# Kernel tuning notes

Measured on AMD Instinct MI355X. Metric: run time of the kernel, lower is better.

## Reference

```python
"""Hybrid bidirectional encoder layer with Hymba-style parallel head groups.

Per layer: x -> RMSNorm -> one combined input projection whose output columns are split into
(a) 2-D neighbourhood attention heads over the (ROWS x GRID_W) token grid and
(b) bidirectional RWKV-7 time-mixing heads (forward and backward scans summed).
The group outputs are concatenated, sent through one output projection and added to the
residual; then RMSNorm -> SwiGLU FFN -> residual. A final RMSNorm closes the trunk.
The same parameter arrays process two request batches.

Inputs:  x_prompt (BATCH, SEQ, D_MODEL), x_sample (DEC_BATCH, DEC_SEQ, D_MODEL), weights.
Outputs: (y_prompt (BATCH, SEQ, D_MODEL), y_sample (DEC_BATCH, DEC_SEQ, D_MODEL)).
"""
import jax
import jax.numpy as jnp
from jax import lax

D_MODEL = 2048
BATCH = 4
SEQ = 8192
DEPTH = 1
DEC_BATCH = 1
DEC_SEQ = 16384

GRID_W = 64
HEAD_DIM = 64
ATT_WIDTH = D_MODEL // 2
RWKV_WIDTH = D_MODEL - ATT_WIDTH
N_ATT_HEADS = ATT_WIDTH // HEAD_DIM
N_RWKV_HEADS = RWKV_WIDTH // HEAD_DIM
WIN_ROWS_MAX = 8
WIN_COLS = 16
DECAY_LORA = 64
ICLR_LORA = 64
GATE_LORA = 160
N_DIR = 2
ATT_COLS = 3 * ATT_WIDTH
RWKV_COLS = 3 * RWKV_WIDTH + N_DIR * DECAY_LORA + N_DIR * ICLR_LORA + GATE_LORA
PROJ_COLS = ATT_COLS + RWKV_COLS
D_FF = ((8 * D_MODEL + 3 * 256 - 1) // (3 * 256)) * 256
RMS_EPS = 1e-6
LNX_EPS = 64e-5


def rmsnorm(x, g):
    xf = x.astype(jnp.float32)
    y = xf * lax.rsqrt(jnp.mean(xf * xf, axis=-1, keepdims=True) + RMS_EPS)
    return (y * g.astype(jnp.float32)).astype(x.dtype)


def neighbourhood_attention(q, k, v, rpb):
    b, t, h, d = q.shape
    rows = t // GRID_W
    kr = min(WIN_ROWS_MAX, rows)
    qg = q.reshape(b, rows, GRID_W, h, d)
    kg = k.reshape(b, rows, GRID_W, h, d)
    vg = v.reshape(b, rows, GRID_W, h, d)
    col = jnp.arange(GRID_W)
    col_start = jnp.clip(col - WIN_COLS // 2, 0, GRID_W - WIN_COLS)
    col_idx = col_start[:, None] + jnp.arange(WIN_COLS)[None, :]
    dcol = col_idx - col[:, None] + (WIN_COLS - 1)
    rpb = rpb.astype(jnp.float32)
    scale = d ** -0.5

    def row_block(r):
        r0 = jnp.clip(r - kr // 2, 0, rows - kr)
        q_r = lax.dynamic_index_in_dim(qg, r, axis=1, keepdims=False)
        k_r = lax.dynamic_slice_in_dim(kg, r0, kr, axis=1)
        v_r = lax.dynamic_slice_in_dim(vg, r0, kr, axis=1)
        k_n = k_r[:, :, col_idx]
        v_n = v_r[:, :, col_idx]
        drow = r0 + jnp.arange(kr) - r + (WIN_ROWS_MAX - 1)
        bias = rpb[:, drow[None, :, None], dcol[:, None, :]]
        s = jnp.einsum('bqhd,bkqjhd->bhqkj', q_r, k_n, preferred_element_type=jnp.float32)
        s = s * scale + bias
        p = jax.nn.softmax(s.reshape(b, h, GRID_W, kr * WIN_COLS), axis=-1)
        p = p.reshape(b, h, GRID_W, kr, WIN_COLS).astype(v.dtype)
        return jnp.einsum('bhqkj,bkqjhd->bqhd', p, v_n)

    out = lax.map(row_block, jnp.arange(rows))
    return jnp.transpose(out, (1, 0, 2, 3, 4)).reshape(b, t, h, d)


def rwkv7_time_mix(u, mu_prev, mu_next, w0, w2, a0, a2, g2, k_k, k_a, r_k, lnx_w, lnx_b):
    b, t, _ = u.shape
    c, h, n = RWKV_WIDTH, N_RWKV_HEADS, HEAD_DIM
    out_dtype = u.dtype
    u_prev = jnp.pad(u[:, :-1], ((0, 0), (1, 0), (0, 0)))
    u_next = jnp.pad(u[:, 1:], ((0, 0), (0, 1), (0, 0)))
    u = u + mu_prev * (u_prev - u) + mu_next * (u_next - u)
    splits = [c, 2 * c, 3 * c, 3 * c + N_DIR * DECAY_LORA, 3 * c + N_DIR * DECAY_LORA + N_DIR * ICLR_LORA]
    r, k, v, wd, ad, gd = jnp.split(u.astype(jnp.float32), splits, axis=-1)
    wd = wd.reshape(b, t, N_DIR, DECAY_LORA)
    ad = ad.reshape(b, t, N_DIR, ICLR_LORA)
    w_log = -jax.nn.softplus(-(w0 + jnp.einsum('btel,elc->btec', jnp.tanh(wd), w2))) - 0.5
    decay = jnp.exp(-jnp.exp(w_log))
    a = jax.nn.sigmoid(a0 + jnp.einsum('btel,elc->btec', ad, a2))
    g = jnp.einsum('btl,lc->btc', jax.nn.sigmoid(gd), g2)
    kk = (k * k_k).reshape(b, t, h, n)
    kk = (kk / jnp.maximum(jnp.sqrt(jnp.sum(kk * kk, axis=-1, keepdims=True)), 1e-12)).reshape(b, t, c)
    k_dir = k[:, :, None, :] * (1.0 + (a - 1.0) * k_a)

    def dirs(z):
        z = z.reshape(b, t, N_DIR, h, n)
        z = jnp.stack([z[:, :, 0], jnp.flip(z[:, :, 1], axis=1)], axis=0)
        return jnp.transpose(z, (2, 0, 1, 3, 4))

    def both(z):
        return jnp.broadcast_to(z[:, :, None, :], (b, t, N_DIR, c))

    xs = (dirs(both(r)), dirs(decay), dirs(k_dir), dirs(both(v)),
          dirs(both(-kk)), dirs(kk[:, :, None, :] * a))

    def step(S, inp):
        r_t, w_t, k_t, v_t, z_t, bb_t = inp
        sz = jnp.einsum('ebhvk,ebhk->ebhv', S, z_t)
        S = S * w_t[..., None, :] + sz[..., None] * bb_t[..., None, :] + v_t[..., None] * k_t[..., None, :]
        return S, jnp.einsum('ebhvk,ebhk->ebhv', S, r_t)

    S0 = jnp.zeros((N_DIR, b, h, n, n), jnp.float32)
    _, ys = lax.scan(step, S0, xs)
    y = ys[:, 0] + jnp.flip(ys[:, 1], axis=0)
    y = jnp.transpose(y, (1, 0, 2, 3))
    mu = jnp.mean(y, axis=-1, keepdims=True)
    var = jnp.mean(jnp.square(y - mu), axis=-1, keepdims=True)
    yn = ((y - mu) * lax.rsqrt(var + LNX_EPS)).reshape(b, t, c) * lnx_w + lnx_b
    bonus = jnp.sum((r * (k_dir[:, :, 0] + k_dir[:, :, 1])).reshape(b, t, h, n) * r_k,
                    axis=-1, keepdims=True) * v.reshape(b, t, h, n)
    out = (yn + bonus.reshape(b, t, c)) * g
    return out.astype(out_dtype)


def encoder_trunk(x, norm1_g, w_in, attn_rpb, attn_out_g, mu_prev, mu_next, w0, w2, a0, a2, g2,
                  k_k, k_a, r_k, lnx_w, lnx_b, w_out, norm2_g, w_gate, w_up, w_down, final_g):
    b, t, _ = x.shape
    for l in range(DEPTH):
        hn = rmsnorm(x, norm1_g[l])
        proj = jnp.einsum('btd,dp->btp', hn, w_in[l])
        q, k, v = jnp.split(proj[..., :ATT_COLS], 3, axis=-1)
        q = q.reshape(b, t, N_ATT_HEADS, HEAD_DIM)
        k = k.reshape(b, t, N_ATT_HEADS, HEAD_DIM)
        v = v.reshape(b, t, N_ATT_HEADS, HEAD_DIM)
        att = neighbourhood_attention(q, k, v, attn_rpb[l]).reshape(b, t, ATT_WIDTH)
        att = rmsnorm(att, attn_out_g[l])
        rw = rwkv7_time_mix(proj[..., ATT_COLS:], mu_prev[l], mu_next[l], w0[l], w2[l], a0[l], a2[l],
                            g2[l], k_k[l], k_a[l], r_k[l], lnx_w[l], lnx_b[l])
        x = x + jnp.einsum('btc,cd->btd', jnp.concatenate([att, rw], axis=-1), w_out[l])
        hn = rmsnorm(x, norm2_g[l])
        ff = jax.nn.silu(hn @ w_gate[l]) * (hn @ w_up[l])
        x = x + ff @ w_down[l]
    return rmsnorm(x, final_g)


def setup_inputs(seed: int = 0) -> dict:
    key = jax.random.key(seed)
    ks = jax.random.split(key, 26)
    f = jnp.float32
    L, C, H = DEPTH, RWKV_WIDTH, N_RWKV_HEADS

    def nrm(k, shape, s):
        return jax.random.normal(k, shape, f) * s

    return {
        'x_prompt': nrm(ks[0], (BATCH, SEQ, D_MODEL), 1.0),
        'x_sample': nrm(ks[1], (DEC_BATCH, DEC_SEQ, D_MODEL), 1.0),
        'norm1_g': 1.0 + nrm(ks[2], (L, D_MODEL), 0.05),
        'w_in': nrm(ks[3], (L, D_MODEL, PROJ_COLS), D_MODEL ** -0.5),
        'attn_rpb': nrm(ks[4], (L, N_ATT_HEADS, 2 * WIN_ROWS_MAX - 1, 2 * WIN_COLS - 1), 0.1),
        'attn_out_g': 1.0 + nrm(ks[5], (L, ATT_WIDTH), 0.05),
        'mu_prev': jax.random.uniform(ks[6], (L, RWKV_COLS), f, 0.0, 0.5),
        'mu_next': jax.random.uniform(ks[7], (L, RWKV_COLS), f, 0.0, 0.5),
        'w0': jax.random.uniform(ks[8], (L, N_DIR, C), f, -6.0, 1.0),
        'w2': nrm(ks[9], (L, N_DIR, DECAY_LORA, C), 0.1),
        'a0': nrm(ks[10], (L, N_DIR, C), 0.1),
        'a2': nrm(ks[11], (L, N_DIR, ICLR_LORA, C), 0.1),
        'g2': nrm(ks[12], (L, GATE_LORA, C), GATE_LORA ** -0.5),
        'k_k': 0.85 + nrm(ks[13], (L, C), 0.05),
        'k_a': 1.0 + nrm(ks[14], (L, C), 0.05),
        'r_k': nrm(ks[15], (L, H, HEAD_DIM), 0.1),
        'lnx_w': 1.0 + nrm(ks[16], (L, C), 0.05),
        'lnx_b': nrm(ks[17], (L, C), 0.02),
        'w_out': nrm(ks[18], (L, D_MODEL, D_MODEL), D_MODEL ** -0.5),
        'norm2_g': 1.0 + nrm(ks[19], (L, D_MODEL), 0.05),
        'w_gate': nrm(ks[20], (L, D_MODEL, D_FF), D_MODEL ** -0.5),
        'w_up': nrm(ks[21], (L, D_MODEL, D_FF), D_MODEL ** -0.5),
        'w_down': nrm(ks[22], (L, D_FF, D_MODEL), D_FF ** -0.5),
        'final_g': 1.0 + nrm(ks[23], (D_MODEL,), 0.05),
    }


def reference(x_prompt, x_sample, norm1_g, w_in, attn_rpb, attn_out_g, mu_prev, mu_next, w0, w2, a0, a2,
              g2, k_k, k_a, r_k, lnx_w, lnx_b, w_out, norm2_g, w_gate, w_up, w_down, final_g):
    y_prompt = encoder_trunk(x_prompt, norm1_g, w_in, attn_rpb, attn_out_g, mu_prev, mu_next, w0, w2, a0, a2,
                             g2, k_k, k_a, r_k, lnx_w, lnx_b, w_out, norm2_g, w_gate, w_up, w_down, final_g)
    y_sample = encoder_trunk(x_sample, norm1_g, w_in, attn_rpb, attn_out_g, mu_prev, mu_next, w0, w2, a0, a2,
                             g2, k_k, k_a, r_k, lnx_w, lnx_b, w_out, norm2_g, w_gate, w_up, w_down, final_g)
    return (y_prompt, y_sample)
```

## Files before the change

### kernel.hip

```cpp
#include <hip/hip_runtime.h>
#include <hip/hip_cooperative_groups.h>
#include <cstdio>
#include <cstdint>
namespace cg = cooperative_groups;
namespace pg8 {
#define PG8_LAS __attribute__((address_space(3)))
typedef unsigned short bf16_t;
typedef short bf16x8 __attribute__((ext_vector_type(8)));
typedef float f32x4 __attribute__((ext_vector_type(4)));
typedef unsigned u32x4 __attribute__((ext_vector_type(4)));
constexpr int BM = 256, BK = 64, HALF = 128, HTB = HALF * BK * 2  , STAGE_BYTES = 8 * HTB, NXCD = 8, WGM = 8;

__host__ __device__ __forceinline__ int lds_byte(int r, int c) { const int st = (r >> 4) * 2 + (c >> 5), rr = r & 15, cc = c & 31, ob = rr * 64 + cc * 2; return st * 1024 + (ob ^ (((ob >> 9) & 1) << 5)); }
__host__ __device__ __forceinline__ void stage_rc(int b, int& R, int& C) { const int st = b / 1024, sb = b % 1024, swz = sb ^ (((sb >> 9) & 1) << 5); R = (st >> 1) * 16 + swz / 64; C = (st & 1) * 32 + (swz % 64) / 2; }
__host__ __device__ __forceinline__ int perm32(int rho) { const int n = rho >> 4, i = rho & 15; return 8 * (i >> 2) + 4 * n + (i & 3); }

struct Unit { int pm, pn; };
struct Gemm { const bf16_t* A; const bf16_t* Bt; int M, N, K, lda, ldb; };

struct StaticOrder {
    int nM, nN, nwg, G, c;
    __host__ __device__ void init(int M, int N, int G_, int c_) { nM = M / BM; nN = N / BM; nwg = nM * nN; G = G_; c = c_; }
    __host__ __device__ bool next(int i, Unit& u) const {
        const long L = (long)i * G + c; if (L >= nwg) return false;
// ... 156 lines not shown
        PG8_WAIT_V(6); PG8_BAR;
    }
    for (;;) {
        const bool has_next = S.next(ui + 1, nxt);
        const char* nA = has_next ? (const char*)g.A + (size_t)nxt.pm * tstepA : cA; const char* nB = has_next ? (const char*)g.Bt + (size_t)nxt.pn * tstepB : cB;
        for (int t = 0; t < nt; t += 2) {
            const bool last = (t == nt - 2);
            const char* a1 = cA + (size_t)(t + 1) * kstep;
            const char* a2 = last ? nA : cA + (size_t)(t + 2) * kstep; const char* b2 = last ? nB : cB + (size_t)(t + 2) * kstep;
            const char* a3 = a2 + kstep; const char* b3 = b2 + kstep;
            if (last && has_next) S.a_ready(nxt);
            if constexpr (SP2) {
            PG8_LDB(B0, 0, 0); PG8_LDB(B1, 0, 1); PG8_SCHED; PG8_LDA(At, 0, 0); PG8_STAGE(PG8_SA(1, 1), a1 + hstepA, voffA);
            PG8_WAIT_V(8); PG8_WAIT_L(0); PG8_BAR; PG8_MMA(0, 0, At, B0); PG8_MMA(0, 1, At, B1); PG8_BAR; PG8_SCHED;
            PG8_LDA(At, 0, 1); PG8_STAGE(PG8_SB(0, 0), b2, voffB); PG8_STAGE(PG8_SB(0, 1), b2 + hstepB, voffB); PG8_STAGE(PG8_SA(0, 0), a2, voffA);
            PG8_WAIT_V(8); PG8_WAIT_L(0); PG8_BAR; PG8_MMA(1, 0, At, B0); PG8_MMA(1, 1, At, B1); PG8_BAR; PG8_SCHED;
            PG8_LDB(B0, 1, 0); PG8_LDB(B1, 1, 1); PG8_SCHED; PG8_LDA(At, 1, 0); PG8_STAGE(PG8_SA(0, 1), a2 + hstepA, voffA);
            PG8_WAIT_V(8); PG8_WAIT_L(0); PG8_BAR; PG8_MMA(0, 0, At, B0); PG8_MMA(0, 1, At, B1); PG8_BAR; PG8_SCHED;
            PG8_LDA(At, 1, 1); PG8_STAGE(PG8_SB(1, 0), b3, voffB); PG8_STAGE(PG8_SB(1, 1), b3 + hstepB, voffB); PG8_STAGE(PG8_SA(1, 0), a3, voffA);
            PG8_WAIT_V(8); PG8_WAIT_L(0); PG8_BAR; PG8_MMA(1, 0, At, B0); PG8_MMA(1, 1, At, B1); PG8_BAR; PG8_SCHED;
            } else {
            PG8_LDB(B0, 0, 0); PG8_SCHED; PG8_LDA(At, 0, 0); PG8_STAGE(PG8_SA(1, 1), a1 + hstepA, voffA);
            PG8_WAIT_L(8); PG8_BAR; PG8_WAIT_L(0); PG8_MMA(0, 0, At, B0); PG8_BAR; PG8_SCHED;
            PG8_LDB(B1, 0, 1); PG8_STAGE(PG8_SB(0, 0), b2, voffB);
            PG8_BAR; PG8_WAIT_L(0); PG8_MMA(0, 1, At, B1); PG8_BAR;
            PG8_LDA(At, 0, 1); PG8_STAGE(PG8_SA(0, 0), a2, voffA);
            PG8_BAR; PG8_WAIT_L(0); PG8_MMA(1, 0, At, B0); PG8_BAR; PG8_SCHED;
            PG8_STAGE(PG8_SB(0, 1), b2 + hstepB, voffB);
            PG8_WAIT_V(6); PG8_BAR; PG8_MMA(1, 1, At, B1); PG8_BAR;
            PG8_LDB(B0, 1, 0); PG8_SCHED; PG8_LDA(At, 1, 0); PG8_STAGE(PG8_SA(0, 1), a2 + hstepA, voffA);
            PG8_WAIT_L(8); PG8_BAR; PG8_WAIT_L(0); PG8_MMA(0, 0, At, B0); PG8_BAR; PG8_SCHED;
            PG8_LDB(B1, 1, 1); PG8_STAGE(PG8_SB(1, 0), b3, voffB);
            PG8_BAR; PG8_WAIT_L(0); PG8_MMA(0, 1, At, B1); PG8_BAR;
            PG8_LDA(At, 1, 1); PG8_STAGE(PG8_SA(1, 0), a3, voffA);
            PG8_BAR; PG8_WAIT_L(0); PG8_MMA(1, 0, At, B0); PG8_BAR; PG8_SCHED;
            PG8_STAGE(PG8_SB(1, 1), b3 + hstepB, voffB);
            PG8_WAIT_V(6); PG8_BAR; PG8_MMA(1, 1, At, B1); PG8_BAR;
            }
        }
        if constexpr (ALIGN_EPI) { if (wr == 0) PG8_BAR; }
        if constexpr (!Epi::AFTER_DRAIN) { E(acc, cur, wr, wc, fr, fq); S.done(cur); }
        if (!has_next) break;
#pragma unroll
        for (int a = 0; a < 2; ++a)
#pragma unroll
            for (int b = 0; b < 2; ++b)
#pragma unroll
                for (int m = 0; m < 4; ++m)
#pragma unroll
                    for (int n = 0; n < 2; ++n) acc[a][b][m][n] = (f32x4){0.f, 0.f, 0.f, 0.f};
        cur = nxt; cA = nA; cB = nB; ++ui;
        if constexpr (ALIGN_EPI) { if (wr == 1) PG8_BAR; }
    }
    PG8_WAIT_V(0);
    if constexpr (!ALIGN_EPI) { if (wr == 0) PG8_BAR; }
    PG8_BAR;
    if constexpr (Epi::AFTER_DRAIN) { E.fused(acc, cur, wr, wc, fr, fq, lds, wid, lane); S.done(cur); }
#undef PG8_SA
#undef PG8_SB
#undef PG8_STAGE
#undef PG8_LDA
#undef PG8_LDB
#undef PG8_MMA
#undef PG8_WAIT_V
#undef PG8_WAIT_L
#undef PG8_BAR
#undef PG8_SCHED
}
}

#define LAS __attribute__((address_space(3)))
typedef unsigned short bf16_t;
typedef short bf16x8 __attribute__((ext_vector_type(8)));
typedef float f32x4 __attribute__((ext_vector_type(4)));
typedef float f32x2 __attribute__((ext_vector_type(2)));
typedef unsigned u32x4 __attribute__((ext_vector_type(4)));
typedef unsigned u32x2 __attribute__((ext_vector_type(2)));

constexpr int M_TOK = 49152, M_PROMPT = 32768, DM = 2048, NPROJ = 6656, NATT = 3072, NRW = 3584, FF = 5632, FF2 = 11264;
constexpr size_t MiB = (size_t)1 << 20;
constexpr size_t WS_BT_IN = 0, WS_BT_OUT = 26 * MiB, WS_BT_GU = 34 * MiB, WS_BT_DOWN = 78 * MiB, WS_BT_W = 100 * MiB, WS_BT_A = 100 * MiB + 512 * 1024, WS_BT_G = 101 * MiB,
                 WS_RSTD1 = 102 * MiB, WS_SS2 = 102 * MiB + 256 * 1024, WS_SS3 = 102 * MiB + 512 * 1024, WS_SSATT = 103 * MiB,
                 WS_R1 = 112 * MiB  , WS_R2 = 448 * MiB  , WS_R3 = 736 * MiB  ,
                 WS_OMD = WS_R2, WS_G = WS_R2 + 192 * MiB, WS_X1B = WS_R1, WS_H = 304 * MiB, WS_SA = 107 * MiB  , WS_QB = 928 * MiB  , WS_END = 992 * MiB;
constexpr size_t OUT_XB = 0, OUT_YF = 0, OUT_YB = 96 * MiB, OUT_A = 192 * MiB;
constexpr int LDS_BYTES = 136 * 1024;
constexpr int NPH = 13;

__device__ __forceinline__ int opaque_tid() { int t = threadIdx.x; asm volatile("" : "+v"(t)); return t; }
struct Args { const float* in[24]; float* out; unsigned char* ws; int ph_lo, ph_hi; };

__device__ __forceinline__ float bf_lo(unsigned w) { return __uint_as_float(w << 16); }
__device__ __forceinline__ float bf_hi(unsigned w) { return __uint_as_float(w & 0xffff0000u); }
__device__ __forceinline__ unsigned pk_bf(float lo, float hi) { return pg8::cvt_pk_bf16(lo, hi); }
__device__ __forceinline__ float wave_sum(float v) { v += __shfl_xor(v, 1); v += __shfl_xor(v, 2); v += __shfl_xor(v, 4); v += __shfl_xor(v, 8); v += __shfl_xor(v, 16); v += __shfl_xor(v, 32); return v; }
__device__ __forceinline__ float half_sum(float v) { v += __shfl_xor(v, 1); v += __shfl_xor(v, 2); v += __shfl_xor(v, 4); v += __shfl_xor(v, 8); v += __shfl_xor(v, 16); return v; }
template <int CTRL> __device__ __forceinline__ float dpp_add(float x) { const int v = __builtin_amdgcn_update_dpp(0, __float_as_int(x), CTRL, 0xF, 0xF, false); return x + __int_as_float(v); }
template <int LPR> __device__ __forceinline__ float row_sum(float x) {
    x = dpp_add<0xB1>(x); x = dpp_add<0x4E>(x); x = dpp_add<0x141>(x); if (LPR == 16) x = dpp_add<0x140>(x); return x;
}

__device__ __forceinline__ void tr_tile(LAS float* tile, const float* src, int ldsrc, int nvalid, const float* sc, int sc_n, bf16_t* dst, int lddst, int k0, int n0, int drow0, int tid) {
    const int kk = tid >> 4, n4 = (tid & 15) * 4;
#pragma unroll
    for (int p = 0; p < 2; ++p) { const int k = kk + 32 * p, n = n0 + n4; f32x4 v = (f32x4){0.f, 0.f, 0.f, 0.f};
        if (n < nvalid) v = *(const f32x4*)(src + (size_t)(k0 + k) * ldsrc + n);
        const float s = (sc != nullptr && (k0 + k) < sc_n) ? sc[k0 + k] : 1.0f;
        tile[k * 65 + n4 + 0] = v[0] * s; tile[k * 65 + n4 + 1] = v[1] * s; tile[k * 65 + n4 + 2] = v[2] * s; tile[k * 65 + n4 + 3] = v[3] * s; }
    __syncthreads();
    const int nn = tid >> 3, kc = (tid & 7) * 8; float e[8];
#pragma unroll
    for (int j = 0; j < 8; ++j) e[j] = tile[(kc + j) * 65 + nn];
    u32x4 w; w.x = pk_bf(e[0], e[1]); w.y = pk_bf(e[2], e[3]); w.z = pk_bf(e[4], e[5]); w.w = pk_bf(e[6], e[7]);
    *(u32x4*)(dst + (size_t)(drow0 + nn) * lddst + k0 + kc) = w;
    __syncthreads();
}

__device__ __forceinline__ void late_weights(const Args& a, LAS unsigned char* lds, int vb, int nvb) {
    const int tid = opaque_tid(); unsigned char* ws = a.ws; LAS float* tile = (LAS float*)lds;
    bf16_t* Bt_out = (bf16_t*)(ws + WS_BT_OUT); bf16_t* Bt_gu = (bf16_t*)(ws + WS_BT_GU); bf16_t* Bt_down = (bf16_t*)(ws + WS_BT_DOWN);
    for (int job = 3328 + vb; job < 12800; job += nvb) {
        const float* src; const float* sc; bf16_t* dst; int ldsrc, scn, lddst, k0, n0, d0;
        if (job < 4352) { const int j = job - 3328, kt = j / 32, nt = j % 32; src = a.in[18]; ldsrc = 2048; sc = a.in[5]; scn = 1024; dst = Bt_out; lddst = 2048; k0 = kt * 64; n0 = nt * 64; d0 = n0; }
        else if (job < 9984) { const int up = job >= 7168, j = job - (up ? 7168 : 4352), kt = j / 88, nt = j % 88; src = up ? a.in[21] : a.in[20]; ldsrc = 5632; sc = a.in[19]; scn = 2048; dst = Bt_gu; lddst = 2048; k0 = kt * 64; n0 = nt * 64; d0 = (n0 / 128) * 256 + (up ? 128 : 0) + (n0 % 128); }
        else { const int j = job - 9984, kt = j / 32, nt = j % 32; src = a.in[22]; ldsrc = 2048; sc = nullptr; scn = 0; dst = Bt_down; lddst = 5632; k0 = kt * 64; n0 = nt * 64; d0 = n0; }
        tr_tile(tile, src, ldsrc, ldsrc, sc, scn, dst, lddst, k0, n0, d0, tid);
    }
}
__device__ __forceinline__ void p0_prologue(const Args& a, LAS unsigned char* lds) {
    const int tid = opaque_tid(), lane = tid & 63, wave = tid >> 6, G = gridDim.x, bx = blockIdx.x;
    unsigned char* ws = a.ws;
    LAS float* tile = (LAS float*)lds;
    bf16_t* Bt_in = (bf16_t*)(ws + WS_BT_IN); bf16_t* Bt_out = (bf16_t*)(ws + WS_BT_OUT); bf16_t* Bt_gu = (bf16_t*)(ws + WS_BT_GU); bf16_t* Bt_down = (bf16_t*)(ws + WS_BT_DOWN);
    for (int job = bx; job < 12800; job += G) {
        if (job < 3328) { const int kt = job / 104, nt = job % 104; tr_tile(tile, a.in[3], 6560, 6560, a.in[2], 2048, Bt_in, 2048, kt * 64, nt * 64, nt * 64, tid); }
        else if (job < 4352) { const int j = job - 3328, kt = j / 32, nt = j % 32; tr_tile(tile, a.in[18], 2048, 2048, a.in[5], 1024, Bt_out, 2048, kt * 64, nt * 64, nt * 64, tid); }
        else if (job < 7168) { const int j = job - 4352, kt = j / 88, nt = j % 88, n0 = nt * 64; tr_tile(tile, a.in[20], 5632, 5632, a.in[19], 2048, Bt_gu, 2048, kt * 64, n0, (n0 / 128) * 256 + (n0 % 128), tid); }
        else if (job < 9984) { const int j = job - 7168, kt = j / 88, nt = j % 88, n0 = nt * 64; tr_tile(tile, a.in[21], 5632, 5632, a.in[19], 2048, Bt_gu, 2048, kt * 64, n0, (n0 / 128) * 256 + 128 + (n0 % 128), tid); }
        else { const int j = job - 9984, kt = j / 32, nt = j % 32; tr_tile(tile, a.in[22], 2048, 2048, nullptr, 0, Bt_down, 5632, kt * 64, nt * 64, nt * 64, tid); }
    }
    bf16_t* Bt_w = (bf16_t*)(ws + WS_BT_W); bf16_t* Bt_a = (bf16_t*)(ws + WS_BT_A); bf16_t* Bt_g = (bf16_t*)(ws + WS_BT_G);
    float* ss2 = (float*)(ws + WS_SS2); float* ss3 = (float*)(ws + WS_SS3);
    const float* w2 = a.in[9]; const float* a2 = a.in[11]; const float* g2 = a.in[12];
    for (int idx = bx * 512 + tid; idx < 2048 * 128; idx += G * 512) { const int n = idx >> 7, k = idx & 127, e = n >> 10, c = n & 1023, e2 = k >> 6, l = k & 63;
        const float wv = (e == e2) ? w2[(size_t)(e * 64 + l) * 1024 + c] : 0.f, av = (e == e2) ? a2[(size_t)(e * 64 + l) * 1024 + c] : 0.f;
        Bt_w[idx] = (bf16_t)(pk_bf(wv, 0.f) & 0xffffu); Bt_a[idx] = (bf16_t)(pk_bf(av, 0.f) & 0xffffu); }
    for (int idx = bx * 512 + tid; idx < 1024 * 256; idx += G * 512) { const int n = idx >> 8, k = idx & 255; const float gv = (k < 160) ? g2[(size_t)k * 1024 + n] : 0.f; Bt_g[idx] = (bf16_t)(pk_bf(gv, 0.f) & 0xffffu); }
    for (int idx = bx * 512 + tid; idx < M_TOK; idx += G * 512) { ss2[idx] = 0.f; ss3[idx] = 0.f; }
    bf16_t* xb = (bf16_t*)((unsigned char*)a.out + OUT_XB); float* rstd1 = (float*)(ws + WS_RSTD1);
    for (int row = bx * 8 + wave; row < M_TOK; row += G * 8) {
        const float* xr = row < M_PROMPT ? a.in[0] + (size_t)row * DM : a.in[1] + (size_t)(row - M_PROMPT) * DM;
        f32x4 v[8]; float ss = 0.f;
#pragma unroll
        for (int i = 0; i < 8; ++i) { v[i] = *(const f32x4*)(xr + i * 256 + lane * 4); ss += (v[i][0] * v[i][0] + v[i][1] * v[i][1]) + (v[i][2] * v[i][2] + v[i][3] * v[i][3]); }
        ss = wave_sum(ss);
        if (lane == 0) rstd1[row] = rsqrtf(ss * (1.0f / 2048.0f) + 1e-6f);
#pragma unroll
        for (int i = 0; i < 8; ++i) { u32x2 w; w.x = pk_bf(v[i][0], v[i][1]); w.y = pk_bf(v[i][2], v[i][3]); *(u32x2*)(xb + (size_t)row * DM + i * 256 + lane * 4) = w; }
    }
}

__device__ __forceinline__ void p2_lora_in(const Args& a) {
    const bf16_t* rw = (const bf16_t*)(a.ws + WS_R1); bf16_t* cat = (bf16_t*)(a.ws + WS_R3);
    const float* mup = a.in[6]; const float* mun = a.in[7];
    for (int idx = blockIdx.x * 512 + opaque_tid(); idx < M_TOK * 256; idx += gridDim.x * 512) {
        const int row = idx >> 8, c = (idx & 255) * 2; unsigned outw = 0u;
        if (c < 416) {
// ... 260 lines not shown
            __syncthreads();
        }
    }
}
struct PostRegs { unsigned X[6][3], A0[4], A1[4], GW[4], YF[4], YB[4], AT[4]; float SS[4]; };
struct PostCtx { const bf16_t* rw; const bf16_t* ab; const bf16_t* gb; const bf16_t* yf; const bf16_t* yb; bf16_t* cat; const float* ssatt; int tid, c0; f32x2 mp2[3], mn2[3], cm2[3], ka2, rk2, lw2, lb2; };
__device__ __forceinline__ void post_load(PostRegs& R, const PostCtx& C, int m0) {
    const int t0 = m0 < M_PROMPT ? (m0 & 8191) : m0 - M_PROMPT, T = m0 < M_PROMPT ? 8192 : 16384;
#pragma unroll
    for (int j = 0; j < 6; ++j) { const int t = t0 - 1 + j; const bool ok = (t >= 0) && (t < T); const bf16_t* p = C.rw + (size_t)(m0 - 1 + j) * NRW + C.c0;
#pragma unroll
        for (int q = 0; q < 3; ++q) R.X[j][q] = ok ? *(const unsigned*)(p + q * 1024) : 0u; }
#pragma unroll
    for (int u = 0; u < 4; ++u) { const size_t m = (size_t)(m0 + u);
        R.A0[u] = *(const unsigned*)(C.ab + m * 2048 + C.c0); R.A1[u] = *(const unsigned*)(C.ab + m * 2048 + 1024 + C.c0); R.GW[u] = *(const unsigned*)(C.gb + m * 1024 + C.c0);
        R.YF[u] = *(const unsigned*)(C.yf + m * 1024 + C.c0); R.YB[u] = *(const unsigned*)(C.yb + m * 1024 + C.c0); R.AT[u] = *(const unsigned*)(C.cat + m * DM + 2 * C.tid);
        R.SS[u] = C.ssatt[m * 16 + (C.tid & 15)]; }
}
#define P5_P2(x) ((f32x2){bf_lo(x), bf_hi(x)})
__device__ __forceinline__ void post_compute(const PostRegs& R, const PostCtx& C, int m0) {
    float s1[4], s2[4], s3[4]; f32x2 yv[4], vm[4];
#pragma unroll
    for (int u = 0; u < 4; ++u) {
        const f32x2 r_ = C.cm2[0] * P5_P2(R.X[u + 1][0]) + C.mp2[0] * P5_P2(R.X[u][0]) + C.mn2[0] * P5_P2(R.X[u + 2][0]);
        const f32x2 k_ = C.cm2[1] * P5_P2(R.X[u + 1][1]) + C.mp2[1] * P5_P2(R.X[u][1]) + C.mn2[1] * P5_P2(R.X[u + 2][1]);
        vm[u] = C.cm2[2] * P5_P2(R.X[u + 1][2]) + C.mp2[2] * P5_P2(R.X[u][2]) + C.mn2[2] * P5_P2(R.X[u + 2][2]);
        yv[u] = P5_P2(R.YF[u]) + P5_P2(R.YB[u]);
        const f32x2 asum = P5_P2(R.A0[u]) + P5_P2(R.A1[u]);
        const f32x2 ks = k_ * ((f32x2){2.0f, 2.0f} + (asum - (f32x2){2.0f, 2.0f}) * C.ka2);
        const f32x2 bt = r_ * ks * C.rk2;
        s1[u] = yv[u].x + yv[u].y; s3[u] = bt.x + bt.y;
    }
#pragma unroll
    for (int u = 0; u < 4; ++u) { s1[u] = row_sum<16>(s1[u]); s3[u] = row_sum<16>(s3[u]); }
#pragma unroll
    for (int u = 0; u < 4; ++u) { s1[u] += __shfl_xor(s1[u], 16); s3[u] += __shfl_xor(s3[u], 16); }
#pragma unroll
    for (int u = 0; u < 4; ++u) { const float mu = s1[u] * (1.0f / 64.0f); yv[u] = yv[u] - (f32x2){mu, mu}; s2[u] = row_sum<16>(yv[u].x * yv[u].x + yv[u].y * yv[u].y); }
#pragma unroll
    for (int u = 0; u < 4; ++u) s2[u] += __shfl_xor(s2[u], 16);
#pragma unroll
    for (int u = 0; u < 4; ++u) { const size_t m = (size_t)(m0 + u);
        const float rs = rsqrtf(s2[u] * (1.0f / 64.0f) + 64e-5f);
        const f32x2 o = (yv[u] * rs * C.lw2 + C.lb2 + vm[u] * s3[u]) * P5_P2(R.GW[u]);
        *(unsigned*)(C.cat + m * DM + 1024 + C.c0) = pk_bf(o.x, o.y);
        const float ra = rsqrtf(row_sum<16>(R.SS[u]) * (1.0f / 1024.0f) + 1e-6f);
        *(unsigned*)(C.cat + m * DM + 2 * C.tid) = pk_bf(bf_lo(R.AT[u]) * ra, bf_hi(R.AT[u]) * ra); }
}
#undef P5_P2
__device__ __forceinline__ void p5_post(const Args& a) {
    PostCtx C; C.tid = opaque_tid(); const int h = C.tid >> 5, cp = C.tid & 31; C.c0 = h * 64 + 2 * cp;
    C.rw = (const bf16_t*)(a.ws + WS_R1); C.ab = (const bf16_t*)((const unsigned char*)a.out + OUT_A); C.gb = (const bf16_t*)(a.ws + WS_G);
    C.yf = (const bf16_t*)((const unsigned char*)a.out + OUT_YF); C.yb = (const bf16_t*)((const unsigned char*)a.out + OUT_YB);
    C.cat = (bf16_t*)(a.ws + WS_R3); C.ssatt = (const float*)(a.ws + WS_SSATT);
#pragma unroll
    for (int q = 0; q < 3; ++q) { C.mp2[q] = *(const f32x2*)(a.in[6] + q * 1024 + C.c0); C.mn2[q] = *(const f32x2*)(a.in[7] + q * 1024 + C.c0); C.cm2[q] = (f32x2){1.0f, 1.0f} - C.mp2[q] - C.mn2[q]; }
    C.ka2 = *(const f32x2*)(a.in[14] + C.c0); C.rk2 = *(const f32x2*)(a.in[15] + C.c0); C.lw2 = *(const f32x2*)(a.in[16] + C.c0); C.lb2 = *(const f32x2*)(a.in[17] + C.c0);
    const int stride = gridDim.x * 4; int m0 = blockIdx.x * 4;
    PostRegs RA, RB;
    if (m0 < M_TOK) post_load(RA, C, m0);
    for (; m0 < M_TOK; m0 += 2 * stride) {
        const bool hb = m0 + stride < M_TOK;
        if (hb) post_load(RB, C, m0 + stride);
        post_compute(RA, C, m0);
        if (m0 + 2 * stride < M_TOK) post_load(RA, C, m0 + 2 * stride);
        if (hb) post_compute(RB, C, m0 + stride);
    }
}
__device__ __forceinline__ void p9_final(const Args& a) {
    const int tid = opaque_tid(), lane = tid & 63, wave = tid >> 6;
    const float* ss3 = (const float*)(a.ws + WS_SS3); const float* fg = a.in[23]; const bf16_t* xb = (const bf16_t*)(a.ws + WS_X1B);
    for (int row = blockIdx.x * 8 + wave; row < M_TOK; row += gridDim.x * 8) {
        const float rs = rsqrtf(ss3[row] * (1.0f / 2048.0f) + 1e-6f); float* o = a.out + (size_t)row * DM; const bf16_t* xi = xb + (size_t)row * DM;
        u32x4 w[4];
#pragma unroll
        for (int i = 0; i < 4; ++i) w[i] = *(const u32x4*)(xi + i * 512 + lane * 8);
#pragma unroll
        for (int i = 0; i < 4; ++i) { const int c = i * 512 + lane * 8; const f32x4 g0 = *(const f32x4*)(fg + c), g1 = *(const f32x4*)(fg + c + 4);
            const f32x4 x0 = (f32x4){bf_lo(w[i].x), bf_hi(w[i].x), bf_lo(w[i].y), bf_hi(w[i].y)}, x1 = (f32x4){bf_lo(w[i].z), bf_hi(w[i].z), bf_lo(w[i].w), bf_hi(w[i].w)};
            *(f32x4*)(o + c) = x0 * rs * g0; *(f32x4*)(o + c + 4) = x1 * rs * g1; }
    }
}

__global__ void __launch_bounds__(512, 2) fwd_mega(Args a) {
    extern __shared__ __attribute__((aligned(16))) unsigned char lds_raw[];
    LAS unsigned char* lds = (LAS unsigned char*)lds_raw;
    cg::grid_group grid = cg::this_grid();
    const int lo = a.ph_lo, hi = a.ph_hi, G = gridDim.x, bx = blockIdx.x;
    unsigned char* ws = a.ws;
#ifndef PH_MASK
#define PH_MASK 0x1fff
#endif
#define IN(k) (((PH_MASK >> (k)) & 1) && lo <= (k) && (k) < hi)
#define SEAM(k) do { if (IN(k) && IN((k) + 1)) grid.sync(); } while (0)
    if (IN(0)) { p0_prologue(a, lds); } SEAM(0);
    if (IN(1)) {
        pg8::Gemm g{(const bf16_t*)((const unsigned char*)a.out + OUT_XB), (const bf16_t*)(ws + WS_BT_IN), M_TOK, NPROJ, DM, DM, DM}; pg8::StaticOrder S; S.init(M_TOK, NPROJ, G, bx);
        pg8::EpiProj E{(bf16_t*)(ws + WS_R2), (bf16_t*)(ws + WS_R1), (const float*)(ws + WS_RSTD1)};
        pg8::gemm_phase<pg8::EpiProj, pg8::StaticOrder, true, true>(lds, g, S, E);
    } SEAM(1);
    if (IN(2)) { p2_lora_in(a); p2_na(a, lds); } SEAM(2);
    {
        const bf16_t* li = (const bf16_t*)(ws + WS_R3) + 1024;
        if (IN(3)) { pg8::Gemm g{li, (const bf16_t*)(ws + WS_BT_W), M_TOK, 2048, 128, DM, 128}; pg8::StaticOrder S; S.init(M_TOK, 2048, G, bx);
          pg8::EpiLora<0> E{(bf16_t*)(ws + WS_OMD), 2048, a.in[8]}; pg8::gemm_phase<pg8::EpiLora<0>, pg8::StaticOrder, true, true>(lds, g, S, E); }
        if (IN(4)) { pg8::Gemm g{li + 128, (const bf16_t*)(ws + WS_BT_A), M_TOK, 2048, 128, DM, 128}; pg8::StaticOrder S; S.init(M_TOK, 2048, G, bx);
          pg8::EpiLora<1> E{(bf16_t*)((unsigned char*)a.out + OUT_A), 2048, a.in[10]}; pg8::gemm_phase<pg8::EpiLora<1>, pg8::StaticOrder, true, true>(lds, g, S, E); }
        if (IN(5)) { pg8::Gemm g{li + 256, (const bf16_t*)(ws + WS_BT_G), M_TOK, 1024, 256, DM, 256}; pg8::StaticOrder S; S.init(M_TOK, 1024, G, bx);
          pg8::EpiLora<2> E{(bf16_t*)(ws + WS_G), 1024, nullptr}; pg8::gemm_phase<pg8::EpiLora<2>, pg8::StaticOrder, true, true>(lds, g, S, E); }
    } SEAM(5);
    if (IN(6)) { p4_scan(a, lds); } SEAM(6);
    if (IN(7)) { p6_corr(a, lds); } SEAM(7);
    if (IN(8)) { p5_post(a); } SEAM(8);
    if (IN(9)) {
        pg8::Gemm g{(const bf16_t*)(ws + WS_R3), (const bf16_t*)(ws + WS_BT_OUT), M_TOK, DM, DM, DM, DM}; pg8::StaticOrder S; S.init(M_TOK, DM, G, bx);
        pg8::EpiOut E{a.in[0], a.in[1], (bf16_t*)(ws + WS_X1B), (float*)(ws + WS_SS2)};
        pg8::gemm_phase<pg8::EpiOut, pg8::StaticOrder, true, true>(lds, g, S, E);
    } SEAM(9);
    if (IN(10)) {
        pg8::Gemm g{(const bf16_t*)(ws + WS_X1B), (const bf16_t*)(ws + WS_BT_GU), M_TOK, FF2, DM, DM, DM}; pg8::StaticOrder S; S.init(M_TOK, FF2, G, bx);
        pg8::EpiGU E{(bf16_t*)(ws + WS_H), (const float*)(ws + WS_SS2)};
        pg8::gemm_phase<pg8::EpiGU, pg8::StaticOrder, true, true>(lds, g, S, E);
    } SEAM(10);
    if (IN(11)) {
        pg8::Gemm g{(const bf16_t*)(ws + WS_H), (const bf16_t*)(ws + WS_BT_DOWN), M_TOK, DM, FF, FF, FF}; pg8::StaticOrder S; S.init(M_TOK, DM, G, bx);
        pg8::EpiDown E{(bf16_t*)(ws + WS_X1B), (float*)(ws + WS_SS3)};
        pg8::gemm_phase<pg8::EpiDown, pg8::StaticOrder, true, true>(lds, g, S, E);
    } SEAM(11);
    if (IN(12)) { p9_final(a); }
}

#ifndef MK_LAUNCHES
#define MK_LAUNCHES 1
#endif
extern "C" void kernel_launch(void* const* d_in, const int* in_sizes, int n_in, void* d_out, int out_size, void* d_ws, size_t ws_size, hipStream_t stream) {
    static int grid = 0;
    if (grid == 0) {
        if (n_in != 24 || out_size != M_TOK * DM || ws_size < WS_END) { fprintf(stderr, "kernel_launch: unexpected shapes: n_in %d out %d ws %zu (need %zu)\n", n_in, out_size, ws_size, (size_t)WS_END); grid = -1; return; }
        if (hipFuncSetAttribute((const void*)fwd_mega, hipFuncAttributeMaxDynamicSharedMemorySize, LDS_BYTES) != hipSuccess) { fprintf(stderr, "kernel_launch: hipFuncSetAttribute failed\n"); grid = -1; return; }
        int dev = 0, cus = 0, per_cu = 0;
        hipGetDevice(&dev); hipDeviceGetAttribute(&cus, hipDeviceAttributeMultiprocessorCount, dev);
        hipOccupancyMaxActiveBlocksPerMultiprocessor(&per_cu, (const void*)fwd_mega, 512, LDS_BYTES);
        (void)hipGetLastError();
        if (per_cu < 1) per_cu = 1;
        grid = cus;
        if (grid % 8 != 0) grid = (grid / 8) * 8;
    }
    if (grid < 0) return;
    Args a{};
    for (int i = 0; i < 24; ++i) a.in[i] = (const float*)d_in[i];
    a.out = (float*)d_out; a.ws = (unsigned char*)d_ws;
    if (MK_LAUNCHES == 1) {
        a.ph_lo = 0; a.ph_hi = NPH; void* args[] = {&a};
        hipError_t e = hipLaunchCooperativeKernel((const void*)fwd_mega, dim3(grid), dim3(512), args, LDS_BYTES, stream);
        if (e != hipSuccess) fprintf(stderr, "cooperative launch failed: %s (grid %d)\n", hipGetErrorString(e), grid);
    } else {
        for (int ph = 0; ph < NPH; ++ph) { a.ph_lo = ph; a.ph_hi = ph + 1; void* args[] = {&a};
            hipError_t e = hipLaunchCooperativeKernel((const void*)fwd_mega, dim3(grid), dim3(512), args, LDS_BYTES, stream);
            if (e != hipSuccess) { fprintf(stderr, "launch %d failed: %s (grid %d)\n", ph, hipGetErrorString(e), grid); break; } }
    }
}
```

Measured before the change: 7.246 ms.

## Replace cooperative grid.sync with hierarchical per-XCD atomic barrier

Adds a two-level grid barrier: blocks first arrive on a per-XCD counter, then one leader per XCD arrives on a top-level counter, and waiters spin on generation words. Every phase seam except the first now uses this barrier instead of cg grid.sync. The intent is to cut cross-die atomic traffic and barrier latency across the 12 seams. In exchange it adds a hipMemsetAsync before each launch plus timeout and spin-cap fallbacks, and it relies on hand-written fences for correctness.

Result: no change. 7.148 ms (-1.4%).

```diff
diff --git a/kernel.hip b/kernel.hip
--- a/kernel.hip
+++ b/kernel.hip
@@ -262,7 +262,7 @@
 constexpr size_t WS_BT_IN = 0, WS_BT_OUT = 26 * MiB, WS_BT_GU = 34 * MiB, WS_BT_DOWN = 78 * MiB, WS_BT_W = 100 * MiB, WS_BT_A = 100 * MiB + 512 * 1024, WS_BT_G = 101 * MiB,
                  WS_RSTD1 = 102 * MiB, WS_SS2 = 102 * MiB + 256 * 1024, WS_SS3 = 102 * MiB + 512 * 1024, WS_SSATT = 103 * MiB,
                  WS_R1 = 112 * MiB  , WS_R2 = 448 * MiB  , WS_R3 = 736 * MiB  ,
-                 WS_OMD = WS_R2, WS_G = WS_R2 + 192 * MiB, WS_X1B = WS_R1, WS_H = 304 * MiB, WS_SA = 107 * MiB  , WS_QB = 928 * MiB  , WS_END = 992 * MiB;
+                 WS_OMD = WS_R2, WS_G = WS_R2 + 192 * MiB, WS_X1B = WS_R1, WS_H = 304 * MiB, WS_SA = 107 * MiB  , WS_BAR = 108 * MiB  , WS_QB = 928 * MiB  , WS_END = 992 * MiB;
 constexpr size_t OUT_XB = 0, OUT_YF = 0, OUT_YB = 96 * MiB, OUT_A = 192 * MiB;
 constexpr int LDS_BYTES = 136 * 1024;
 constexpr int NPH = 13;
@@ -689,17 +689,88 @@
     }
 }
 
+#define XB_TMO      128
+#define XB_XCNT(j)  (256  + 64 * (j))
+#define XB_XSUB(j)  (1280 + 64 * (j))
+#define XB_XGEN(j)  (2304 + 64 * (j))
+#define XB_TOP      3328
+#define XB_TOPGEN   3392
+#define XCD_BAR_WORDS 3456
+#define XB_SPIN_CAP (1u << 18)
+
+__device__ __forceinline__ unsigned xb_ld(unsigned* p)              { return __hip_atomic_load(p, __ATOMIC_RELAXED, __HIP_MEMORY_SCOPE_AGENT); }
+__device__ __forceinline__ unsigned xb_add(unsigned* p, unsigned v) { return __hip_atomic_fetch_add(p, v, __ATOMIC_RELAXED, __HIP_MEMORY_SCOPE_AGENT); }
+__device__ __forceinline__ unsigned xb_xcc_id() { return (unsigned)__builtin_amdgcn_s_getreg((3 << 11) | 20) & 0xFu; }
+#define XB_SPIN(cond, bar) do { unsigned _sp = 0; while (cond) { __builtin_amdgcn_s_sleep(1); \
+    if ((++_sp & 255u) == 0u) { if (xb_ld(&(bar)[XB_TMO])) break; if (_sp > XB_SPIN_CAP) { atomicAdd(&(bar)[XB_TMO], 1u); break; } } } } while (0)
+
+struct XcdBarrier {
+    unsigned* bar; unsigned x;
+    volatile LAS unsigned* st;
+};
+
+__device__ __forceinline__ XcdBarrier xcd_barrier_post(unsigned* bar, volatile LAS unsigned* st) {
+    XcdBarrier b; b.bar = bar; b.x = xb_xcc_id(); b.st = st;
+    if (threadIdx.x == 0) (void)xb_add(&bar[XB_XCNT(b.x)], 1u);
+    return b;
+}
+__device__ __forceinline__ void xcd_barrier_complete(unsigned* bar, unsigned x, unsigned& nloc, unsigned& nx) {
+    const unsigned G = gridDim.x * gridDim.y * gridDim.z;
+    unsigned sum, cnt, mine, sp = 0u;
+    for (;;) {
+        sum = 0u; cnt = 0u; mine = 0u;
+#pragma unroll
+        for (unsigned j = 0; j < 16; ++j) { const unsigned c = xb_ld(&bar[XB_XCNT(j)]); sum += c; cnt += (c > 0u) ? 1u : 0u; mine = (j == x) ? c : mine; }
+        if (sum == G) break;
+        __builtin_amdgcn_s_sleep(1);
+        if ((++sp & 255u) == 0u) { if (xb_ld(&bar[XB_TMO])) break; if (sp > XB_SPIN_CAP) { atomicAdd(&bar[XB_TMO], 1u); break; } }
+    }
+    nloc = mine > 0u ? mine : 1u; nx = cnt > 0u ? cnt : 1u;
+}
+
+__device__ __forceinline__ void xcd_barrier(const XcdBarrier& b) {
+    asm volatile("s_waitcnt vmcnt(0)" ::: "memory");
+    __syncthreads();
+    if (threadIdx.x == 0) {
+        unsigned* bar = b.bar;
+        __builtin_amdgcn_s_waitcnt(0);
+        unsigned nloc = b.st[0], nx = b.st[1];
+        if (nloc == 0u) { xcd_barrier_complete(bar, b.x, nloc, nx); b.st[0] = nloc; b.st[1] = nx; }
+        const unsigned old = xb_add(&bar[XB_XSUB(b.x)], 1u);
+        const unsigned gen = old / nloc;
+        if (old + 1u == (gen + 1u) * nloc) {
+            __builtin_amdgcn_fence(__ATOMIC_RELEASE, "agent");
+            asm volatile("s_waitcnt vmcnt(0)" ::: "memory");
+            const unsigned og = xb_add(&bar[XB_TOP], 1u);
+            const unsigned tg = og / nx;
+            if (og + 1u == (tg + 1u) * nx) xb_add(&bar[XB_TOPGEN], 1u);
+            else XB_SPIN(xb_ld(&bar[XB_TOPGEN]) == tg, bar);
+            __builtin_amdgcn_fence(__ATOMIC_ACQUIRE, "agent");
+            xb_add(&bar[XB_XGEN(b.x)], 1u);
+            asm volatile("s_waitcnt vmcnt(0)" ::: "memory");
+        } else {
+            XB_SPIN(xb_ld(&bar[XB_XGEN(b.x)]) == gen, bar);
+            __builtin_amdgcn_fence(__ATOMIC_ACQUIRE, "agent");
+            asm volatile("s_waitcnt vmcnt(0)" ::: "memory");
+        }
+    }
+    __syncthreads();
+}
 __global__ void __launch_bounds__(512, 2) fwd_mega(Args a) {
     extern __shared__ __attribute__((aligned(16))) unsigned char lds_raw[];
     LAS unsigned char* lds = (LAS unsigned char*)lds_raw;
     cg::grid_group grid = cg::this_grid();
     const int lo = a.ph_lo, hi = a.ph_hi, G = gridDim.x, bx = blockIdx.x;
     unsigned char* ws = a.ws;
+    volatile LAS unsigned* xst = (volatile LAS unsigned*)(lds + LDS_BYTES - 16);
+    if (threadIdx.x == 0) { xst[0] = 0u; xst[1] = 0u; }
+    __syncthreads();
+    const XcdBarrier xbar = xcd_barrier_post((unsigned*)(ws + WS_BAR), xst);
 #ifndef PH_MASK
 #define PH_MASK 0x1fff
 #endif
 #define IN(k) (((PH_MASK >> (k)) & 1) && lo <= (k) && (k) < hi)
-#define SEAM(k) do { if (IN(k) && IN((k) + 1)) grid.sync(); } while (0)
+#define SEAM(k) do { if (IN(k) && IN((k) + 1)) { if ((k) == 0) grid.sync(); else xcd_barrier(xbar); } } while (0)
     if (IN(0)) { p0_prologue(a, lds); } SEAM(0);
     if (IN(1)) {
         pg8::Gemm g{(const bf16_t*)((const unsigned char*)a.out + OUT_XB), (const bf16_t*)(ws + WS_BT_IN), M_TOK, NPROJ, DM, DM, DM}; pg8::StaticOrder S; S.init(M_TOK, NPROJ, G, bx);
@@ -758,6 +829,7 @@
     for (int i = 0; i < 24; ++i) a.in[i] = (const float*)d_in[i];
     a.out = (float*)d_out; a.ws = (unsigned char*)d_ws;
     if (MK_LAUNCHES == 1) {
+        (void)hipMemsetAsync((unsigned char*)d_ws + WS_BAR, 0, 16384, stream);
         a.ph_lo = 0; a.ph_hi = NPH; void* args[] = {&a};
         hipError_t e = hipLaunchCooperativeKernel((const void*)fwd_mega, dim3(grid), dim3(512), args, LDS_BYTES, stream);
         if (e != hipSuccess) fprintf(stderr, "cooperative launch failed: %s (grid %d)\n", hipGetErrorString(e), grid);
```
